# Optimization experiments

Hardware: AMD Instinct MI355X
Metric: run time of the kernel (lower is better)

## Reference

```python
import math
import jax
import jax.numpy as jnp
from jax import lax

D_MODEL = 1024
BATCH = 4
SEQ = 8192
DEPTH = 2

GRID_W = 64
CTX_LEN = 256

RW_HEADS = 6
RW_HEAD_DIM = 64
RW_WIDTH = 384
RW_DECAY_LORA = 64
RW_AAA_LORA = 64
RW_GATE_LORA = 128
RW_GN_EPS = 64e-5

S5_GROUPS = 16
S5_GROUP_CH = 16
S5_WIDTH = 256
S5_STATE = 64
S5_DT_MIN = 1e-3
S5_DT_MAX = 1e-1

ML_HEADS = 4
ML_HEAD_DIM = 96
ML_WIDTH = 384
ML_CHUNK = 64
ML_EPS = 1e-5

D_FF = 2816
N_BRANCH = 3
N_MOD = 9
LN_EPS = 1e-5
DEEPNORM_ALPHA = (2.0 * DEPTH) ** 0.25
DEEPNORM_BETA = (8.0 * DEPTH) ** -0.25

CONV_COLS = 3 * RW_WIDTH + 2 * ML_WIDTH
IN_SPLITS = (CONV_COLS, ML_WIDTH, ML_WIDTH, 4 * ML_HEADS, S5_WIDTH, RW_DECAY_LORA, RW_AAA_LORA, RW_GATE_LORA, N_BRANCH * D_MODEL)
IN_WIDTH = CONV_COLS + 2 * ML_WIDTH + 4 * ML_HEADS + S5_WIDTH + RW_DECAY_LORA + RW_AAA_LORA + RW_GATE_LORA + N_BRANCH * D_MODEL


def _split(z, sizes):
    parts, start = [], 0
    for s in sizes:
        parts.append(z[..., start:start + s])
        start += s
    return parts


def _standardize(x, eps):
    xf = x.astype(jnp.float32)
    xc = xf - jnp.mean(xf, axis=-1, keepdims=True)
    return xc * lax.rsqrt(jnp.mean(xc * xc, axis=-1, keepdims=True) + eps)


def _post_norm(x, delta, g, b):
    y = _standardize(DEEPNORM_ALPHA * x + delta, LN_EPS) * g.astype(jnp.float32) + b.astype(jnp.float32)
    return y.astype(x.dtype)


def _modulation(cvec, w, b):
    m = jnp.dot(jax.nn.silu(cvec), w) + b
    return jnp.split(m[..., None, :], N_MOD, axis=-1)


def _swiglu(u, wg, wu, wd):
    return jnp.dot(jax.nn.silu(jnp.dot(u, wg)) * jnp.dot(u, wu), wd)


def _ffn_half(x, shift, scale, gate, wg, wu, wd, g, b):
    u = x * (1.0 + scale) + shift
    return _post_norm(x, 0.5 * gate * _swiglu(u, wg, wu, wd), g, b)


def _conv_grid(z, w):
    b, l, ch = z.shape
    rows = l // GRID_W
    y = lax.conv_general_dilated(z.reshape(b, rows, GRID_W, ch), w[:, :, None, :].astype(z.dtype),
                                 window_strides=(1, 1), padding='SAME',
                                 dimension_numbers=('NHWC', 'HWIO', 'NHWC'), feature_group_count=ch)
    return y.reshape(b, l, ch)


def _conv_seq(z, w):
    wr = w[1].astype(z.dtype)
    zp = jnp.pad(z, ((0, 0), (1, 1), (0, 0)))
    return zp[:, :-2] * wr[0] + zp[:, 1:-1] * wr[1] + zp[:, 2:] * wr[2]


def _rwkv7_scan(r, w, k, v, kk, a, s0, reverse):
    def step(s, inp):
        r_t, w_t, k_t, v_t, kk_t, a_t = inp
        sa = jnp.einsum('bhvk,bhk->bhv', s, kk_t)
        s = s * w_t[:, :, None, :] - sa[..., None] * (kk_t * a_t)[:, :, None, :] + v_t[..., None] * k_t[:, :, None, :]
        return s, jnp.einsum('bhvk,bhk->bhv', s, r_t)
    xs = tuple(jnp.moveaxis(t, 1, 0) for t in (r, w, k, v, kk, a))
    s_fin, ys = lax.scan(step, s0, xs, reverse=reverse)
    return jnp.moveaxis(ys, 0, 1), s_fin


def _rwkv7_branch(r, k, v, w_dn, a_dn, g_dn, p, init):
    b, l, _ = r.shape
    f32 = jnp.float32
    hd = lambda t: t.astype(f32).reshape(b, l, RW_HEADS, RW_HEAD_DIM)
    rh, vh = hd(r), hd(v)
    kk = hd(k * p['rw_k_k'])
    kk = kk * lax.rsqrt(jnp.maximum(jnp.sum(kk * kk, axis=-1, keepdims=True), 1e-24))
    g = jnp.dot(jax.nn.sigmoid(g_dn), p['rw_g_up'])
    r_k = p['rw_r_k'].astype(f32)
    y_sum, bonus, finals = None, None, []
    for d, rev in enumerate((False, True)):
        w_log = -jax.nn.softplus(-(p['rw_w0'][d] + jnp.dot(jnp.tanh(w_dn), p['rw_w_up'][d]))) - 0.5
        decay = jnp.exp(-jnp.exp(w_log.astype(f32)))
        a = jax.nn.sigmoid(p['rw_a0'][d] + jnp.dot(a_dn, p['rw_a_up'][d]))
        k_d = hd(k * (1.0 + (a - 1.0) * p['rw_k_a']))
        s0 = jnp.zeros((b, RW_HEADS, RW_HEAD_DIM, RW_HEAD_DIM), f32) if init is None else init[d]
        y_d, s_d = _rwkv7_scan(rh, hd(decay), k_d, vh, kk, hd(a), s0, rev)
        bonus_d = jnp.sum(rh * k_d * r_k, axis=-1, keepdims=True) * vh
        y_sum = y_d if y_sum is None else y_sum + y_d
        bonus = bonus_d if bonus is None else bonus + bonus_d
        finals.append(s_d)
    y = _standardize(y_sum, RW_GN_EPS).reshape(b, l, RW_WIDTH) * p['rw_gn_g'].astype(f32) + p['rw_gn_b'].astype(f32)
    y = (y + bonus.reshape(b, l, RW_WIDTH)) * g
    return y.astype(r.dtype), finals


def _diag_combine(e1, e2):
    a1, b1 = e1
    a2, b2 = e2
    return a1 * a2, a2 * b1 + b2


def _s5_direction(ug, a_re, a_im, log_dt, b_re, b_im, c_re, c_im, x0, reverse):
    f32 = jnp.float32
    lam = lax.complex(jnp.minimum(a_re.astype(f32), -1e-4), a_im.astype(f32))
    a_bar = jnp.exp(lam * jnp.exp(log_dt.astype(f32))[:, None])
    b_bar = ((a_bar - 1.0) / lam)[..., None] * lax.complex(b_re.astype(f32), b_im.astype(f32))
    bu = jnp.einsum('blgh,gnh->blgn', ug.astype(jnp.complex64), b_bar)
    if reverse:
        bu = bu[:, ::-1]
    if x0 is not None:
        bu = bu.at[:, 0].add(a_bar * x0)
    a_seq = jnp.broadcast_to(a_bar, (1,) + bu.shape[1:])
    _, xs = lax.associative_scan(_diag_combine, (a_seq, bu), axis=1)
    y = jnp.einsum('blgn,ghn->blgh', xs, lax.complex(c_re.astype(f32), c_im.astype(f32))).real
    if reverse:
        y = y[:, ::-1]
    return y, xs[:, -1]


def _s5_branch(u, p, init):
    b, l, _ = u.shape
    f32 = jnp.float32
    ug = u.astype(f32).reshape(b, l, S5_GROUPS, S5_GROUP_CH)
    y = ug * p['s5_d'].astype(f32).reshape(S5_GROUPS, S5_GROUP_CH)
    finals = []
    for d, rev in enumerate((False, True)):
        y_d, x_d = _s5_direction(ug, p['s5_a_re'][d], p['s5_a_im'][d], p['s5_log_dt'][d],
                                 p['s5_b_re'][d], p['s5_b_im'][d], p['s5_c_re'][d], p['s5_c_im'][d],
                                 None if init is None else init[d], rev)
        y = y + y_d
        finals.append(x_d)
    y = jax.nn.gelu(y.reshape(b, l, S5_WIDTH))
    y = y * jax.nn.sigmoid(jnp.dot(y, p['s5_glu_w'].astype(f32)) + p['s5_glu_b'].astype(f32))
    return y.astype(u.dtype), finals


def _mlstm_direction(q, k, v, ig, fg, state0, reverse):
    if reverse:
        q, k, v, ig, fg = (t[:, ::-1] for t in (q, k, v, ig, fg))
    b, l, h, dh = q.shape
    nc = l // ML_CHUNK

    def chunks(t):
        t = t.reshape((b, nc, ML_CHUNK) + t.shape[2:])
        return jnp.moveaxis(jnp.moveaxis(t, 1, 0), 3, 2)

    lower_tri = jnp.tril(jnp.ones((ML_CHUNK, ML_CHUNK), dtype=bool))

    def step(carry, inp):
        c_prev, n_prev, m_prev = carry
        qc, kc, vc, ic, fc = inp
        bcum = jnp.cumsum(fc, axis=-1)
        logd = jnp.where(lower_tri, bcum[..., :, None] - bcum[..., None, :] + ic[..., None, :], -jnp.inf)
        log_inter = bcum + m_prev[..., None]
        m = jnp.maximum(log_inter, jnp.max(logd, axis=-1))
        inter = jnp.exp(log_inter - m)
        s = jnp.einsum('bhjd,bhsd->bhjs', qc, kc) * jnp.exp(logd - m[..., None])
        num = inter[..., None] * jnp.einsum('bhvk,bhjk->bhjv', c_prev, qc) + jnp.einsum('bhjs,bhsv->bhjv', s, vc)
        den = inter * jnp.einsum('bhk,bhjk->bhj', n_prev, qc) + jnp.sum(s, axis=-1)
        hc = num / jnp.maximum(jnp.abs(den), jnp.exp(-m))[..., None]
        b_last = bcum[..., -1]
        log_w = b_last[..., None] - bcum + ic
        m_new = jnp.maximum(b_last + m_prev, jnp.max(log_w, axis=-1))
        wgt = jnp.exp(log_w - m_new[..., None])
        dec = jnp.exp(b_last + m_prev - m_new)
        c_new = dec[..., None, None] * c_prev + jnp.einsum('bhs,bhsv,bhsk->bhvk', wgt, vc, kc)
        n_new = dec[..., None] * n_prev + jnp.einsum('bhs,bhsk->bhk', wgt, kc)
        return (c_new, n_new, m_new), hc

    state, hs = lax.scan(step, state0, tuple(chunks(t) for t in (q, k, v, ig, fg)))
    hs = jnp.moveaxis(jnp.moveaxis(hs, 2, 3), 0, 1).reshape(b, l, h, dh)
    if reverse:
        hs = hs[:, ::-1]
    return hs, state


def _mlstm_branch(q, k, v, o, gl, p, init):
    b, l, _ = q.shape
    f32 = jnp.float32
    hd = lambda t: t.astype(f32).reshape(b, l, ML_HEADS, ML_HEAD_DIM)
    qh = hd(jax.nn.silu(q))
    kh = hd(jax.nn.silu(k)) * (ML_HEAD_DIM ** -0.5)
    vh = hd(v)
    gates = gl.astype(f32).reshape(b, l, 2, 2, ML_HEADS) + p['ml_gate_b'].astype(f32)
    h_sum, finals = None, []
    for d, rev in enumerate((False, True)):
        if init is None:
            s0 = (jnp.zeros((b, ML_HEADS, ML_HEAD_DIM, ML_HEAD_DIM), f32),
                  jnp.zeros((b, ML_HEADS, ML_HEAD_DIM), f32),
                  jnp.zeros((b, ML_HEADS), f32))
        else:
            s0 = init[d]
        h_d, s_d = _mlstm_direction(qh, kh, vh, gates[:, :, d, 0], jax.nn.log_sigmoid(gates[:, :, d, 1]), s0, rev)
# ... rest of the reference not shown
```

## Files before the change

### kernel.hip

```cpp
#include <hip/hip_runtime.h>
#include <hip/hip_cooperative_groups.h>
#include <cstdio>
namespace cg = cooperative_groups;

typedef unsigned short bf16_t;
typedef _Float16 hf;
typedef hf hf4 __attribute__((ext_vector_type(4)));
typedef hf hf8 __attribute__((ext_vector_type(8)));
typedef __attribute__((ext_vector_type(8))) short bf16x8;
typedef __attribute__((ext_vector_type(4))) float f32x4;
typedef unsigned int u32x4 __attribute__((ext_vector_type(4)));

#define M_LAT 32768
#define M_ALL 33792
#define NTHR 256
#define LDS_BYTES 73728
#define ALPHA 1.41421356237f

#define W_GU0 0
#define W_D0 5767168
#define W_GU1 8650752
#define W_D1 14417920
#define W_IN 17301504
#define W_WUP0 23740416
// ... 392 lines not shown
    f32x4 acc[4][4]; ZERO_ACC(acc)
    gemm_main(p.U + (size_t)m0 * 1024, 1024, p.W + W_IN + (size_t)(2704 + tn * 128) * 1024, 1024, 1024, acc, lds);
    EPI_BEGIN(m0, tn * 128)
      Z[(size_t)row * 256 + col] = (hf)val;
    EPI_END
  }
}
__device__ __forceinline__ void ph_z_ml(const P& p, char* lds) {
  EPI_VARS
  hf* Z = ML_Z(p); float* GL = ML_GL(p);
  const int Mt = 264;
  STREAM_BEGIN(Mt, 13, 13, (p.U + (size_t)(tm * 128) * 1024), (p.W + W_IN + (size_t)(1152 + tn * 128) * 1024), 1024, 1024, 1024)
    const int m0 = tm * 128;
    if (tn < 12) {
      EPI_BEGIN(m0, tn * 128)
        Z[(size_t)row * 1536 + col] = (hf)val;
      EPI_END
    } else {
      EPI_BEGIN(m0, 0)
        if (col < 16) GL[(size_t)row * 16 + col] = val;
      EPI_END
    }
  STREAM_END
}

template <int which>
__device__ __forceinline__ void ph_conv(const P& p, int l) {
  constexpr int nch = which == 0 ? 144 : 96;
  constexpr int ldin = which == 0 ? 1152 : 1536;
  constexpr int cbase = which == 0 ? 0 : 1152;
  const hf* Zin = which == 0 ? RW_ZRW(p) : ML_Z(p);
  const float* cw = p.in[12] + (size_t)l * 9 * 1920;
  const unsigned total = (unsigned)(M_ALL / 4) * nch;
  for (unsigned idx = blockIdx.x * NTHR + get_tid(); idx < (total + 63u) / 64u * 64u; idx += gridDim.x * NTHR) {
    const bool act = idx < total;
    const int tg = act ? (int)(idx / (unsigned)nch) : 0; const int ch = act ? (int)(idx % (unsigned)nch) : 0; const int c0 = ch * 8;
    const int m0 = tg * 4;
    float o[4][8];
#pragma unroll
    for (int t = 0; t < 4; ++t)
#pragma unroll
      for (int i = 0; i < 8; ++i) o[t][i] = 0.f;
    const bool lat = m0 < M_LAT;
    const int bb = m0 >> 13, tt = lat ? (m0 & 8191) : ((m0 - M_LAT) & 255);
    const int gr = tt >> 6, gc0 = lat ? (tt & 63) : tt;
    const int ncol = lat ? 64 : 256;
#pragma unroll
    for (int dr = -1; dr <= 1; ++dr) {
      const int rr = gr + dr;
      const bool rowok = lat ? (rr >= 0 && rr < 128) : (dr == 0);
      if (!rowok) continue;
      const float* w = cw + ((dr + 1) * 3) * 1920 + cbase + c0;
      float wv[3][8];
#pragma unroll
      for (int k = 0; k < 3; ++k) { const float4 a = *(const float4*)(w + k * 1920), b = *(const float4*)(w + k * 1920 + 4);
        wv[k][0] = a.x; wv[k][1] = a.y; wv[k][2] = a.z; wv[k][3] = a.w; wv[k][4] = b.x; wv[k][5] = b.y; wv[k][6] = b.z; wv[k][7] = b.w; }
      const int mrow = lat ? ((bb << 13) + rr * 64) : (m0 - gc0);
#pragma unroll
      for (int cc = 0; cc < 6; ++cc) {
        const int col = gc0 - 1 + cc;
        if (col < 0 || col >= ncol) continue;
        const hf8 z = *(const hf8*)(Zin + (size_t)(mrow + col) * ldin + c0);
        float zf[8];
#pragma unroll
        for (int i = 0; i < 8; ++i) zf[i] = (float)z[i];
#pragma unroll
        for (int t = 0; t < 4; ++t) {
          const int k = cc - t;
          if (k >= 0 && k < 3) {
#pragma unroll
            for (int i = 0; i < 8; ++i) o[t][i] += zf[i] * wv[k][i];
          }
        }
      }
    }
#pragma unroll
    for (int t = 0; t < 4; ++t) {
      const int m = m0 + t;
      if (which == 0) {
        const bool isk = act && (c0 >= 384) && (c0 < 768);
        float kkv[8]; float ss = 0.f;
        if (isk) {
          const float* kkw = p.in[18] + (size_t)l * 384 + (c0 - 384);
#pragma unroll
          for (int i = 0; i < 8; ++i) { kkv[i] = o[t][i] * kkw[i]; ss += kkv[i] * kkv[i]; }
        } else {
#pragma unroll
          for (int i = 0; i < 8; ++i) kkv[i] = 0.f;
        }
        ss += __shfl_xor(ss, 1); ss += __shfl_xor(ss, 2); ss += __shfl_xor(ss, 4);
        if (act) {
          hf8 ov;
#pragma unroll
          for (int i = 0; i < 8; ++i) ov[i] = (hf)o[t][i];
          *(hf8*)(RW_RKV(p) + (size_t)m * 1152 + c0) = ov;
          if (isk) {
            const float rn = rsqrtf(fmaxf(ss, 1e-24f));
            hf8 kv;
#pragma unroll
            for (int i = 0; i < 8; ++i) kv[i] = (hf)(kkv[i] * rn);
            *(hf8*)(RW_KK(p) + (size_t)m * 384 + (c0 - 384)) = kv;
          }
        }
      } else if (act) {
        const float sc = c0 >= 384 ? 0.10206207261596575f : 1.f;
        hf8 ov;
#pragma unroll
        for (int i = 0; i < 8; ++i) ov[i] = (hf)(siluf_(o[t][i]) * sc);
        *(hf8*)(ML_QK(p) + (size_t)m * 768 + c0) = ov;
      }
    }
  }
}

__device__ __forceinline__ void ph_lora(const P& p, int l, char* lds) {
  EPI_VARS
  hf* ZRW = RW_ZRW(p); const hf* RKV = RW_RKV(p); const bf16_t* LA = RW_LA(p); const hf* KK = RW_KK(p);
  hf* KD = RW_KD(p); hf* KA = RW_KA(p);
  const int Mt = 264;
  for (int it = 0;; ++it) {
    int tm, q; if (!tile_map(it, Mt, 15, 15, tm, q)) break; const int job = q / 3, tn = q % 3; const int m0 = tm * 128, n0 = tn * 128;
    f32x4 acc[4][4]; ZERO_ACC(acc)
    if (job < 2) {
      const int d = job;
      gemm_small_t<1>(LA + (size_t)m0 * 256, 256, p.W + (d ? W_WUP1 : W_WUP0) + (size_t)n0 * 64, 64, acc, lds);
      const float* w0 = p.in[13] + (size_t)(l * 2 + d) * 384;
#pragma unroll
      for (int m = 0; m < 4; ++m) {
        const int row = m0 + wr * 64 + m * 16 + fr;
#pragma unroll
        for (int n = 0; n < 4; ++n) {
          const int cb = n0 + wc * 64 + n * 16 + fq * 4;
          const float4 wv = *(const float4*)(w0 + cb);
          const float wa[4] = {wv.x, wv.y, wv.z, wv.w};
          hf4 o;
#pragma unroll
          for (int j = 0; j < 4; ++j) { const float e = sigmoidf_(wa[j] + acc[m][n][j]) * 0.6065306597126334f; o[j] = (hf)(1.f - __expf(-e)); }
          *(hf4*)(ZRW + (size_t)row * 1152 + d * 384 + cb) = o;
        }
      }
    } else if (job < 4) {
      const int d = job - 2;
      gemm_small_t<1>(LA + (size_t)m0 * 256 + 64, 256, p.W + (d ? W_AUP1 : W_AUP0) + (size_t)n0 * 64, 64, acc, lds);
      const float* a0 = p.in[15] + (size_t)(l * 2 + d) * 384; const float* kaw = p.in[19] + (size_t)l * 384;
#pragma unroll
      for (int m = 0; m < 4; ++m) {
        const int row = m0 + wr * 64 + m * 16 + fr;
#pragma unroll
        for (int n = 0; n < 4; ++n) {
          const int cb = n0 + wc * 64 + n * 16 + fq * 4;
          const float4 av = *(const float4*)(a0 + cb), kv = *(const float4*)(kaw + cb);
          const float aa[4] = {av.x, av.y, av.z, av.w}, ka_[4] = {kv.x, kv.y, kv.z, kv.w};
          const hf4 k4 = *(const hf4*)(RKV + (size_t)row * 1152 + 384 + cb), kk4 = *(const hf4*)(KK + (size_t)row * 384 + cb);
          hf4 okd, oka;
#pragma unroll
          for (int j = 0; j < 4; ++j) { const float a = sigmoidf_(aa[j] + acc[m][n][j]); okd[j] = (hf)((float)k4[j] * (1.f + (a - 1.f) * ka_[j])); oka[j] = (hf)((float)kk4[j] * a); }
          *(hf4*)(KD + ((size_t)d * M_ALL + row) * 384 + cb) = okd;
          *(hf4*)(KA + ((size_t)d * M_ALL + row) * 384 + cb) = oka;
        }
      }
    } else {
      gemm_small_t<2>(LA + (size_t)m0 * 256 + 128, 256, p.W + W_GUP + (size_t)n0 * 128, 128, acc, lds);
#pragma unroll
      for (int m = 0; m < 4; ++m) {
        const int row = m0 + wr * 64 + m * 16 + fr;
#pragma unroll
        for (int n = 0; n < 4; ++n) {
          const int cb = n0 + wc * 64 + n * 16 + fq * 4;
          hf4 o; o[0] = (hf)acc[m][n][0]; o[1] = (hf)acc[m][n][1]; o[2] = (hf)acc[m][n][2]; o[3] = (hf)acc[m][n][3];
          *(hf4*)(ZRW + (size_t)row * 1152 + 768 + cb) = o;
        }
      }
    }
  }
}

typedef float f32x2 __attribute__((ext_vector_type(2)));
#define RW_CH 16
#define RW_BUF 21504
__device__ __forceinline__ void rw_cvt_store(char* dst, uint4 q) {
  const hf8 h = __builtin_bit_cast(hf8, q);
  f32x4 a, b;
  a[0] = (float)h[0]; a[1] = (float)h[1]; a[2] = (float)h[2]; a[3] = (float)h[3];
  b[0] = (float)h[4]; b[1] = (float)h[5]; b[2] = (float)h[6]; b[3] = (float)h[7];
  *(f32x4*)dst = a; *(f32x4*)(dst + 16) = b;
}
__device__ __forceinline__ void ph_rwscan(const P& p, char* lds) {
  const hf* ZRW = RW_ZRW(p); hf* RKV = RW_RKV(p); const hf* KK = RW_KK(p);
  const int tid = get_tid(), lane = tid & 63, wid = tid >> 6;
  char* pbuf = lds + 3 * RW_BUF + wid * 2048;
  char* ybuf = lds + 3 * RW_BUF + 8192;
  for (int t = blockIdx.x; t < 192; t += gridDim.x) {
    const int rqq = t & 3, h = (t >> 2) % 6, b = (t / 24) & 3, d = t / 96;
    const int rsub = lane >> 4, g = lane & 15; const int rl = wid * 4 + rsub;
    const int sgn = d ? -1 : 1;
    const bool grpA = tid < 128; const int t2 = tid & 127;
    const int sstep = t2 >> 3, sseg = t2 & 7;
    const hf* g0 = grpA ? (RKV + h * 64 + sseg * 8) : (RW_KD(p) + (size_t)d * M_ALL * 384 + h * 64 + sseg * 8);
    const size_t ld0 = grpA ? 1152 : 384;
    const hf* g1 = grpA ? (KK + h * 64 + sseg * 8) : (RW_KA(p) + (size_t)d * M_ALL * 384 + h * 64 + sseg * 8);
    const hf* g2 = grpA ? (ZRW + d * 384 + h * 64 + sseg * 8) : (RKV + 768 + h * 64 + rqq * 16 + (t2 & 1) * 8);
    const int s2 = grpA ? sstep : (t2 >> 1);
    const bool has2 = grpA || t2 < 32;
    const int o0 = (grpA ? 0 : 12288) + sstep * 256 + sseg * 32;
    const int o1 = (grpA ? 4096 : 16384) + sstep * 256 + sseg * 32;
    const int o2 = grpA ? (8192 + sstep * 256 + sseg * 32) : (20480 + (t2 >> 1) * 64 + (t2 & 1) * 32);
    hf* g_y = d == 0 ? (RKV + 384 + h * 64 + rqq * 16 + (tid & 1) * 8) : (RW_YR(p) + h * 64 + rqq * 16 + (tid & 1) * 8);
    const int ldy = d == 0 ? 1152 : 384;
    uint4 q0, q1, q2;
#define RW_M0(pp) ((pp) < 256 ? (M_LAT + b * 256 + (d ? 255 - (pp) : (pp))) : (b * 8192 + (d ? 8447 - (pp) : (pp) - 256)))
#define RW_GLOAD(c) { const int mb_ = RW_M0((c) * RW_CH); const size_t mm = (size_t)(mb_ + sgn * sstep); \
      q0 = *(const uint4*)(g0 + mm * ld0); q1 = *(const uint4*)(g1 + mm * 384); \
      if (has2) { const size_t m2 = (size_t)(mb_ + sgn * s2); q2 = *(const uint4*)(g2 + m2 * 1152); } }
#define RW_SSTORE(c) { char* bb_ = lds + ((c) % 3) * RW_BUF; rw_cvt_store(bb_ + o0, q0); rw_cvt_store(bb_ + o1, q1); if (has2) rw_cvt_store(bb_ + o2, q2); }
    f32x2 S01 = (f32x2){0.f, 0.f}, S23 = (f32x2){0.f, 0.f};
    RW_GLOAD(0) RW_SSTORE(0)
    RW_GLOAD(1) RW_SSTORE(1)
    __syncthreads();
    const int NCH = 8448 / RW_CH;
    for (int c = 0; c < NCH; ++c) {
      if (c + 2 < NCH) RW_GLOAD(c + 2)
      if (c > 0 && tid < 32) {
        const int mb_ = RW_M0((c - 1) * RW_CH); const size_t mv = (size_t)(mb_ + sgn * (tid >> 1));
        *(uint4*)(g_y + mv * ldy) = *(const uint4*)(ybuf + ((c - 1) & 1) * 512 + tid * 16);
      }
      const char* cb = lds + (c % 3) * RW_BUF + g * 16;
      const char* vb = lds + (c % 3) * RW_BUF + 20480 + rl * 4;
      f32x4 R4[RW_CH], K4[RW_CH], D4[RW_CH], KD4[RW_CH], KA4[RW_CH]; float VV[RW_CH];
#define RW_LDS(s_) { R4[s_] = *(const f32x4*)(cb + (s_) * 256); K4[s_] = *(const f32x4*)(cb + 4096 + (s_) * 256); D4[s_] = *(const f32x4*)(cb + 8192 + (s_) * 256); \
        KD4[s_] = *(const f32x4*)(cb + 12288 + (s_) * 256); KA4[s_] = *(const f32x4*)(cb + 16384 + (s_) * 256); VV[s_] = *(const float*)(vb + (s_) * 64); }
      RW_LDS(0) RW_LDS(1) RW_LDS(2)
#pragma unroll
      for (int s = 0; s < RW_CH; ++s) {
        if (s + 3 < RW_CH) RW_LDS(s + 3)
        const f32x4 r4 = R4[s], k4 = K4[s], d4 = D4[s], kd4 = KD4[s], ka4 = KA4[s]; const float vv = VV[s];
        const f32x2 k01 = {k4[0], k4[1]}, k23 = {k4[2], k4[3]}, d01 = {d4[0], d4[1]}, d23 = {d4[2], d4[3]};
        const f32x2 kd01 = {kd4[0], kd4[1]}, kd23 = {kd4[2], kd4[3]}, ka01 = {ka4[0], ka4[1]}, ka23 = {ka4[2], ka4[3]};
        const f32x2 r01 = {r4[0], r4[1]}, r23 = {r4[2], r4[3]};
        const f32x2 sa2 = __builtin_elementwise_fma(S23, k23, S01 * k01);
        float sa = sa2[0] + sa2[1];
        sa = rowsum16(sa);
        const f32x2 vv2 = {vv, vv}; const f32x2 nsa = {-sa, -sa};
        f32x2 T01 = __builtin_elementwise_fma(-S01, d01, S01), T23 = __builtin_elementwise_fma(-S23, d23, S23);
        T01 = __builtin_elementwise_fma(vv2, kd01, T01); T23 = __builtin_elementwise_fma(vv2, kd23, T23);
        S01 = __builtin_elementwise_fma(nsa, ka01, T01); S23 = __builtin_elementwise_fma(nsa, ka23, T23);
        const f32x2 y2 = __builtin_elementwise_fma(S23, r23, S01 * r01);
        *(float*)(pbuf + (((s & 7) * 4 + rsub) * 16 + g) * 4) = y2[0] + y2[1];
        if ((s & 7) == 7) {
          if (lane < 32) {
            const char* pr = pbuf + lane * 64;
            const f32x4 a0 = *(const f32x4*)(pr), a1 = *(const f32x4*)(pr + 16), a2 = *(const f32x4*)(pr + 32), a3 = *(const f32x4*)(pr + 48);
            const f32x4 sm = (a0 + a1) + (a2 + a3);
            const float y = (sm[0] + sm[1]) + (sm[2] + sm[3]);
            *(hf*)(ybuf + (c & 1) * 512 + (((s >> 3) * 8 + (lane >> 2)) * 16 + wid * 4 + (lane & 3)) * 2) = (hf)y;
          }
        }
      }
      if (c + 2 < NCH) RW_SSTORE(c + 2)
      __syncthreads();
    }
    if (tid < 32) {
      const int mb_ = RW_M0((NCH - 1) * RW_CH); const size_t mv = (size_t)(mb_ + sgn * (tid >> 1));
      *(uint4*)(g_y + mv * ldy) = *(const uint4*)(ybuf + ((NCH - 1) & 1) * 512 + tid * 16);
    }
    __syncthreads();
  }
}

__device__ __forceinline__ void ph_rwpost(const P& p, int l) {
  const hf* ZRW = RW_ZRW(p); const hf* RKV = RW_RKV(p); const hf* YR = RW_YR(p);
  const int lane = get_tid() & 63, wid = get_tid() >> 6;
  const int nw = gridDim.x * 4;
  for (int t = blockIdx.x * 4 + wid; t < M_ALL * 6; t += nw) {
    const int m = t / 6, h = t % 6; const int c = h * 64 + lane;
    const float ys = (float)RKV[(size_t)m * 1152 + 384 + c] + (float)YR[(size_t)m * 384 + c];
    const float mean = wavesum(ys) * (1.f / 64.f);
    const float xc = ys - mean;
    const float var = wavesum(xc * xc) * (1.f / 64.f);
    float y = xc * rsqrtf(var + 64e-5f) * p.in[21][(size_t)l * 384 + c] + p.in[22][(size_t)l * 384 + c];
    const float r = (float)RKV[(size_t)m * 1152 + c], v = (float)RKV[(size_t)m * 1152 + 768 + c];
    const float rk = p.in[20][(size_t)l * 384 + c];
    const float kd0 = (float)RW_KD(p)[(size_t)m * 384 + c], kd1 = (float)RW_KD(p)[((size_t)M_ALL + m) * 384 + c];
    const float bs = wavesum(r * (kd0 + kd1) * rk);
    y = (y + bs * v) * (float)ZRW[(size_t)m * 1152 + 768 + c];
    p.Y[(size_t)m * 1024 + c] = f2bf(y);
  }
}

struct S5C { float ar, ai; float br[16], bi[16]; };
__device__ __forceinline__ void s5_consts(const P& p, int l, int d, int g, int n, S5C& c) {
  const int ig = (l * 2 + d) * 16 + g;
  const float lr = fminf(p.in[23][(size_t)ig * 64 + n], -1e-4f), li = p.in[24][(size_t)ig * 64 + n];
  const float dt = expf(p.in[25][ig]);
  const float mag = expf(lr * dt);
  c.ar = mag * cosf(li * dt); c.ai = mag * sinf(li * dt);
  const float nr = c.ar - 1.f, ni = c.ai; const float den = 1.f / (lr * lr + li * li);
  const float cr = (nr * lr + ni * li) * den, ci = (ni * lr - nr * li) * den;
  const float* bre = p.in[26] + ((size_t)ig * 64 + n) * 16; const float* bim = p.in[27] + ((size_t)ig * 64 + n) * 16;
#pragma unroll
  for (int h = 0; h < 16; ++h) { const float xr = bre[h], xi = bim[h]; c.br[h] = cr * xr - ci * xi; c.bi[h] = cr * xi + ci * xr; }
}
__device__ __forceinline__ int s5_m0(int b, int tc) { return tc < 128 ? b * 8192 + tc * 64 : M_LAT + b * 256 + (tc - 128) * 64; }
__device__ __forceinline__ int chain_pos(int d, int tc) { return d == 0 ? (tc < 128 ? tc + 4 : tc - 128) : (tc < 128 ? 131 - tc : 131 - tc); }
__device__ __forceinline__ void ph_s5_pass(const P& p, int l, int pass, char* lds, int vb, int nvb) {
  const int tid = get_tid(), lane = tid & 63, wid = tid >> 6, fr = lane & 15, fq = lane >> 4;
  float* ub = (float*)(lds + wid * 8448);
  char* xs = lds + wid * 8448 + 4096;
  const hf* Z = S5_ZH(p); float2* E = S5_E(p); const float2* X = S5_X(p); bf16_t* YG = S5_YG(p);
  const int nw = nvb * 4;
  for (int t = vb * 4 + wid; t < 4 * 132 * 16; t += nw) {
    const int g = t & 15, tc = (t >> 4) % 132, b = t / (16 * 132);
    const int m0 = s5_m0(b, tc);
#pragma unroll
    for (int i = 0; i < 4; ++i) { const int e = lane + i * 64; const int tok = e >> 2, q = e & 3;
      const hf4 zv = *(const hf4*)(Z + (size_t)(m0 + tok) * 256 + g * 16 + q * 4);
      *(float4*)(ub + tok * 16 + q * 4) = make_float4((float)zv[0], (float)zv[1], (float)zv[2], (float)zv[3]); }
    f32x4 yacc[4];
#pragma unroll
    for (int i = 0; i < 4; ++i) yacc[i] = (f32x4){0.f, 0.f, 0.f, 0.f};
    for (int d = 0; d < 2; ++d) {
      S5C c; s5_consts(p, l, d, g, lane, c);
      const int cp = chain_pos(d, tc);
      const size_t sidx = (((size_t)(d * 4 + b) * 132 + cp) * 16 + g) * 64 + lane;
      float xr = 0.f, xi = 0.f;
      hf8 cf[4];
      if (pass == 3) {
        float2 x0 = X[sidx]; xr = x0.x; xi = x0.y;
        const int ig = (l * 2 + d) * 16 + g;
#pragma unroll
        for (int ks = 0; ks < 4; ++ks) {
          const int c0 = ks * 32 + fq * 8;
          const float* src_ = (c0 < 64 ? p.in[28] : p.in[29]) + ((size_t)ig * 16 + fr) * 64 + (c0 & 63);
          const float sg = c0 < 64 ? 1.f : -1.f;
          const float4 v0 = *(const float4*)src_, v1 = *(const float4*)(src_ + 4);
          cf[ks][0] = (hf)(sg * v0.x); cf[ks][1] = (hf)(sg * v0.y); cf[ks][2] = (hf)(sg * v0.z); cf[ks][3] = (hf)(sg * v0.w);
          cf[ks][4] = (hf)(sg * v1.x); cf[ks][5] = (hf)(sg * v1.y); cf[ks][6] = (hf)(sg * v1.z); cf[ks][7] = (hf)(sg * v1.w);
        }
      }
#pragma unroll 1
      for (int jb = 0; jb < 4; ++jb) {
        const int tb = d ? 3 - jb : jb;
#pragma unroll 4
        for (int jj = 0; jj < 16; ++jj) {
          const int t16 = d ? 15 - jj : jj;
          const float* u = ub + (tb * 16 + t16) * 16;
          float br = 0.f, bi = 0.f;
#pragma unroll
          for (int h = 0; h < 16; ++h) { const float uv = u[h]; br += c.br[h] * uv; bi += c.bi[h] * uv; }
          const float nr = c.ar * xr - c.ai * xi + br, ni = c.ar * xi + c.ai * xr + bi;
          xr = nr; xi = ni;
          if (pass == 3) { *(hf*)(xs + t16 * 272 + lane * 2) = (hf)xr; *(hf*)(xs + t16 * 272 + 128 + lane * 2) = (hf)xi; }
        }
        if (pass == 3) {
          f32x4 acc = (f32x4){0.f, 0.f, 0.f, 0.f};
#pragma unroll
          for (int ks = 0; ks < 4; ++ks) {
            const hf8 af = *(const hf8*)(xs + fr * 272 + ks * 64 + fq * 16);
            acc = __builtin_amdgcn_mfma_f32_16x16x32_f16(af, cf[ks], acc, 0, 0, 0);
          }
#pragma unroll
          for (int i = 0; i < 4; ++i) if (i == tb) yacc[i] += acc;
        }
      }
      if (pass == 1) E[sidx] = make_float2(xr, xi);
    }
    if (pass == 3) {
      const float dsk = p.in[30][(size_t)l * 256 + g * 16 + fr];
#pragma unroll
      for (int i = 0; i < 4; ++i)
#pragma unroll
        for (int j = 0; j < 4; ++j) {
          const int tok = i * 16 + fq * 4 + j;
          float y = yacc[i][j] + dsk * ub[tok * 16 + fr];
          const float inner = 0.7978845608028654f * (y + 0.044715f * y * y * y);
          y = 0.5f * y * (1.f + tanhf_(inner));
          YG[(size_t)(m0 + tok) * 256 + g * 16 + fr] = f2bf(y);
        }
    }
  }
}
__device__ __forceinline__ void ph_s5_carry(const P& p, int l, int vb, int nvb) {
  float2* E = S5_E(p); float2* X = S5_X(p);
  for (int t = vb * NTHR + get_tid(); t < 8192; t += nvb * NTHR) {
    const int n = t & 63, g = (t >> 6) & 15, b = (t >> 10) & 3, d = t >> 12;
    const int ig = (l * 2 + d) * 16 + g;
    const float lr = fminf(p.in[23][(size_t)ig * 64 + n], -1e-4f), li = p.in[24][(size_t)ig * 64 + n];
    const float dt = expf(p.in[25][ig]);
    const float mag = expf(lr * dt * 64.f);
    float ar = expf(lr * dt) * cosf(li * dt), ai = expf(lr * dt) * sinf(li * dt);
#pragma unroll
    for (int i = 0; i < 6; ++i) { const float r2 = ar * ar - ai * ai, i2 = 2.f * ar * ai; ar = r2; ai = i2; }
    (void)mag;
    float xr = 0.f, xi = 0.f;
    const size_t base = (((size_t)(d * 4 + b) * 132) * 16 + g) * 64 + n;
    for (int cp0 = 0; cp0 < 132; cp0 += 12) {
      float2 ev[12];
#pragma unroll
      for (int u = 0; u < 12; ++u) ev[u] = E[base + (size_t)(cp0 + u) * 1024];
#pragma unroll
      for (int u = 0; u < 12; ++u) {
        X[base + (size_t)(cp0 + u) * 1024] = make_float2(xr, xi);
        const float nr = ar * xr - ai * xi + ev[u].x, ni = ar * xi + ai * xr + ev[u].y;
        xr = nr; xi = ni;
      }
    }
  }
}
__device__ __forceinline__ void ph_glu(const P& p, int l, char* lds, int vb, int nvb) {
  EPI_VARS
  const bf16_t* YG = S5_YG(p);
  const int Mt = 264;
  const float* gb = p.in[32] + (size_t)l * 256;
  for (int it = 0;; ++it) {
    int tm, tn; if (!tile_map_v(vb, nvb, it, Mt, 2, 2, tm, tn)) break; const int m0 = tm * 128, n0 = tn * 128;
    f32x4 acc[4][4]; ZERO_ACC(acc)
    gemm_main(YG + (size_t)m0 * 256, 256, p.W + W_GLU + (size_t)n0 * 256, 256, 256, acc, lds);
    EPI_BEGIN(m0, n0)
      const float y = bf2f(YG[(size_t)row * 256 + col]);
      p.Y[(size_t)row * 1024 + 384 + col] = f2bf(y * sigmoidf_(val + gb[col]));
    EPI_END
  }
}

__device__ __forceinline__ void sub_barrier(unsigned* cnt, unsigned target) {
  asm volatile("s_waitcnt vmcnt(0)" ::: "memory");
  __syncthreads();
  if (__builtin_amdgcn_workitem_id_x() == 0) {
    __builtin_amdgcn_fence(__ATOMIC_RELEASE, "agent");
    asm volatile("s_waitcnt vmcnt(0)" ::: "memory");
    __hip_atomic_fetch_add(cnt, 1u, __ATOMIC_RELAXED, __HIP_MEMORY_SCOPE_AGENT);
    unsigned sp = 0;
    while (__hip_atomic_load(cnt, __ATOMIC_RELAXED, __HIP_MEMORY_SCOPE_AGENT) < target) { __builtin_amdgcn_s_sleep(2); if (++sp > (1u << 22)) break; }
    __builtin_amdgcn_fence(__ATOMIC_ACQUIRE, "agent");
    asm volatile("s_waitcnt vmcnt(0)" ::: "memory");
  }
  __syncthreads();
}
__device__ __forceinline__ void ph_s5_stage(const P& p, int l, char* lds, int vb, int nvb) {
  unsigned* cnt = p.bar + 3584;
  const unsigned base = (unsigned)(l * 4) * (unsigned)nvb;
  ph_z_s5(p, lds, vb, nvb);            sub_barrier(cnt, base + 1u * nvb);
  ph_s5_pass(p, l, 1, lds, vb, nvb);   sub_barrier(cnt, base + 2u * nvb);
  ph_s5_carry(p, l, vb, nvb);          sub_barrier(cnt, base + 3u * nvb);
  ph_s5_pass(p, l, 3, lds, vb, nvb);   sub_barrier(cnt, base + 4u * nvb);
  ph_glu(p, l, lds, vb, nvb);
}

__device__ __forceinline__ float logsigf_(float x) { return fminf(x, 0.f) - log1pf(__expf(-fabsf(x))); }
__device__ __forceinline__ void ml_gates(const P& p, int l, int d, int h, int m0, int lane, float& bcum, float& ic) {
  const int tok = d ? 63 - lane : lane;
  const float* gl = ML_GL(p) + (size_t)(m0 + tok) * 16;
  const float* gb = p.in[33] + (size_t)(l * 2 + d) * 8;
  ic = gl[d * 8 + h] + gb[h];
  float f = logsigf_(gl[d * 8 + 4 + h] + gb[4 + h]);
#pragma unroll
  for (int o = 1; o < 64; o <<= 1) { float v = __shfl_up(f, o); if (lane >= o) f += v; }
  bcum = f;
}
__device__ __forceinline__ void ml_gates2(const P& p, int l, int d, int h, int m0, int lane, float& bc, float& ic, float& tot) {
  const float* gl = ML_GL(p) + (size_t)(m0 + lane) * 16;
  const float* gb = p.in[33] + (size_t)(l * 2 + d) * 8;
  ic = gl[d * 8 + h] + gb[h];
  const float f0 = logsigf_(gl[d * 8 + 4 + h] + gb[4 + h]);
  float f = f0;
#pragma unroll
  for (int o = 1; o < 64; o <<= 1) { float v = __shfl_up(f, o); if (lane >= o) f += v; }
  tot = __shfl(f, 63);
  bc = d ? (tot - f + f0) : f;
}
#define MLQ 208
#define MLS 144
__device__ __forceinline__ void ph_ml_a(const P& p, int l, char* lds) {
  char* vt = lds; char* kt = lds + 13824; float* wg = (float*)(lds + 27648);
  const int tid = get_tid(), lane = tid & 63, wid = tid >> 6, fr = lane & 15, fq = lane >> 4;
  const hf* QK = ML_QK(p); const hf* Z = ML_Z(p);
  for (int t = blockIdx.x; t < 4224; t += gridDim.x) {
    const int tc = t % 132, h = (t / 132) & 3, b = (t / 528) & 3, d = t / 2112;
    const int m0 = s5_m0(b, tc); const int cp = chain_pos(d, tc);
    const size_t task = ((size_t)((d * 4 + b) * 4 + h)) * 132 + cp;
    if (wid == 0) {
      float bc, ic, tot; ml_gates2(p, l, d, h, m0, lane, bc, ic, tot);
      const float lw = tot - bc + ic;
      float mx = lw;
      for (int o = 32; o > 0; o >>= 1) mx = fmaxf(mx, __shfl_xor(mx, o));
      wg[lane] = __expf(lw - mx);
      if (lane == 0) { ML_SC(p)[task * 2] = mx; ML_SC(p)[task * 2 + 1] = tot; }
    }
    __syncthreads();
    for (int e = tid; e < 64 * 12; e += NTHR) {
      const int tok = e & 63, q = e >> 6;
      const hf8 kv = *(const hf8*)(QK + (size_t)(m0 + tok) * 768 + 384 + h * 96 + q * 8);
      const hf8 vv = *(const hf8*)(Z + (size_t)(m0 + tok) * 1536 + 768 + h * 96 + q * 8);
      const float w = wg[tok];
#pragma unroll
      for (int i = 0; i < 8; ++i) {
        *(hf*)(kt + (q * 8 + i) * MLS + tok * 2) = kv[i];
        *(hf*)(vt + (q * 8 + i) * MLS + tok * 2) = (hf)((float)vv[i] * w);
      }
    }
    __syncthreads();
    float* dc = ML_DC(p) + task * 9216;
#pragma unroll 1
    for (int bi = 0; bi < 9; ++bi) {
      const int idx = wid * 9 + bi; const int mb = idx / 6, nb = idx % 6;
      f32x4 acc = (f32x4){0.f, 0.f, 0.f, 0.f};
#pragma unroll
      for (int ks = 0; ks < 2; ++ks) {
        const hf8 af = *(const hf8*)(vt + (mb * 16 + fr) * MLS + ks * 64 + fq * 16);
        const hf8 bf = *(const hf8*)(kt + (nb * 16 + fr) * MLS + ks * 64 + fq * 16);
        acc = __builtin_amdgcn_mfma_f32_16x16x32_f16(af, bf, acc, 0, 0, 0);
      }
#pragma unroll
      for (int j = 0; j < 4; ++j) dc[(mb * 16 + fq * 4 + j) * 96 + nb * 16 + fr] = acc[j];
    }
    if (tid < 96) {
      float s = 0.f;
      for (int j = 0; j < 64; ++j) s += wg[j] * (float)*(const hf*)(kt + tid * MLS + j * 2);
      ML_DN(p)[task * 96 + tid] = s;
    }
    __syncthreads();
  }
}
__device__ __forceinline__ void ph_ml_b(const P& p) {
  float* DC = ML_DC(p); float* DN = ML_DN(p); const float* SC = ML_SC(p); float* MP = ML_MP(p);
  for (int t = blockIdx.x * NTHR + get_tid(); t < 32 * 9312; t += gridDim.x * NTHR) {
    const int chain = t / 9312, e = t % 9312;
    float cur = 0.f, mprev = 0.f;
    for (int cp0 = 0; cp0 < 132; cp0 += 12) {
      float dl[12], ml_[12], bl_[12];
#pragma unroll
      for (int u = 0; u < 12; ++u) {
        const size_t task = (size_t)chain * 132 + cp0 + u;
        dl[u] = e < 9216 ? DC[task * 9216 + e] : DN[task * 96 + (e - 9216)];
        ml_[u] = SC[task * 2]; bl_[u] = SC[task * 2 + 1];
      }
#pragma unroll
      for (int u = 0; u < 12; ++u) {
        const size_t task = (size_t)chain * 132 + cp0 + u;
        float* slot = e < 9216 ? DC + task * 9216 + e : DN + task * 96 + (e - 9216);
        *slot = cur;
        if (e == 0) MP[task] = mprev;
        const float mnew = fmaxf(bl_[u] + mprev, ml_[u]);
        cur = __expf(bl_[u] + mprev - mnew) * cur + __expf(ml_[u] - mnew) * dl[u];
        mprev = mnew;
      }
    }
  }
}
__device__ __forceinline__ void ph_ml_c(const P& p, int l, char* lds) {
  char* qs = lds; char* ks = lds + 13312; char* vt = lds + 26624; char* cs = lds + 40448; char* ps = lds + 60416;
  float* fl = (float*)(lds + 69632);
  float* bc = fl; float* icv = fl + 128; float* mr = fl + 256; float* inter = fl + 320; float* den = fl + 384; float* nq = fl + 448; float* nst = fl + 512;
  const int tid = get_tid(), lane = tid & 63, wid = tid >> 6, fr = lane & 15, fq = lane >> 4;
  const hf* QK = ML_QK(p); const hf* Z = ML_Z(p);
  const int ntc = (l == 1) ? 128 : 132;
  for (int t = blockIdx.x; t < 16 * ntc; t += gridDim.x) {
    const int tc = t % ntc, h = (t / ntc) & 3, b = t / (4 * ntc);
    const int m0 = s5_m0(b, tc);
    for (int e = tid; e < 64 * 12; e += NTHR) {
      const int tok = e & 63, q = e >> 6;
      *(hf8*)(qs + tok * MLQ + q * 16) = *(const hf8*)(QK + (size_t)(m0 + tok) * 768 + h * 96 + q * 8);
      *(hf8*)(ks + tok * MLQ + q * 16) = *(const hf8*)(QK + (size_t)(m0 + tok) * 768 + 384 + h * 96 + q * 8);
      const hf8 vv = *(const hf8*)(Z + (size_t)(m0 + tok) * 1536 + 768 + h * 96 + q * 8);
#pragma unroll
      for (int i = 0; i < 8; ++i) *(hf*)(vt + (q * 8 + i) * MLS + tok * 2) = vv[i];
    }
    if (wid < 2) { float bcv, ic, tot; ml_gates2(p, l, wid, h, m0, lane, bcv, ic, tot); bc[wid * 64 + lane] = bcv; icv[wid * 64 + lane] = ic; }
    f32x4 hs[6];
#pragma unroll
    for (int n = 0; n < 6; ++n) hs[n] = (f32x4){0.f, 0.f, 0.f, 0.f};
    for (int d = 0; d < 2; ++d) {
      const int cp = chain_pos(d, tc);
      const size_t task = ((size_t)((d * 4 + b) * 4 + h)) * 132 + cp;
      const float mprev = ML_MP(p)[task];
      __syncthreads();
      {
        const float* cg = ML_DC(p) + task * 9216;
        for (int e = tid; e < 96 * 24; e += NTHR) {
          const int v = e / 24, q = e % 24;
          const float4 c4 = *(const float4*)(cg + v * 96 + q * 4);
          hf4 o; o[0] = (hf)c4.x; o[1] = (hf)c4.y; o[2] = (hf)c4.z; o[3] = (hf)c4.w;
          *(hf4*)(cs + v * MLQ + q * 8) = o;
        }
        if (tid < 96) nst[tid] = ML_DN(p)[task * 96 + tid];
      }
      const float* bcd = bc + d * 64; const float* icd = icv + d * 64;
      if (tid < 64) {
        const int j = tid; const float bj = bcd[j];
        float mx = bj + mprev;
        if (d == 0) { for (int s = 0; s <= j; ++s) mx = fmaxf(mx, bj - bcd[s] + icd[s]); }
        else { for (int s = j; s < 64; ++s) mx = fmaxf(mx, bj - bcd[s] + icd[s]); }
        mr[j] = mx; inter[j] = __expf(bj + mprev - mx);
      }
      __syncthreads();
      if (tid < 64) {
        float s1 = 0.f;
        for (int k = 0; k < 96; ++k) s1 += nst[k] * (float)*(const hf*)(qs + tid * MLQ + k * 2);
        nq[tid] = s1;
      }
      {
        f32x4 sacc[4];
#pragma unroll
        for (int n = 0; n < 4; ++n) sacc[n] = (f32x4){0.f, 0.f, 0.f, 0.f};
#pragma unroll
        for (int kk = 0; kk < 3; ++kk) {
          const hf8 af = *(const hf8*)(qs + (wid * 16 + fr) * MLQ + kk * 64 + fq * 16);
#pragma unroll
          for (int n = 0; n < 4; ++n) {
            const hf8 bf = *(const hf8*)(ks + (n * 16 + fr) * MLQ + kk * 64 + fq * 16);
            sacc[n] = __builtin_amdgcn_mfma_f32_16x16x32_f16(af, bf, sacc[n], 0, 0, 0);
          }
        }
        float rs[4] = {0.f, 0.f, 0.f, 0.f};
#pragma unroll
        for (int n = 0; n < 4; ++n) {
          const int s = n * 16 + fr; const float bs = bcd[s] - icd[s];
#pragma unroll
          for (int jj = 0; jj < 4; ++jj) {
            const int j = wid * 16 + fq * 4 + jj;
            const bool valid = d == 0 ? (s <= j) : (s >= j);
            const float val = valid ? sacc[n][jj] * __expf(bcd[j] - bs - mr[j]) : 0.f;
            rs[jj] += val;
            *(hf*)(ps + j * MLS + s * 2) = (hf)val;
          }
        }
        __syncthreads();
#pragma unroll
        for (int jj = 0; jj < 4; ++jj) {
          const float r = rowsum16(rs[jj]);
          const int j = wid * 16 + fq * 4 + jj;
          if (fr == 0) den[j] = inter[j] * nq[j] + r;
        }
      }
      f32x4 acc[6];
#pragma unroll
      for (int n = 0; n < 6; ++n) acc[n] = (f32x4){0.f, 0.f, 0.f, 0.f};
#pragma unroll
      for (int kk = 0; kk < 3; ++kk) {
        const hf8 af = *(const hf8*)(qs + (wid * 16 + fr) * MLQ + kk * 64 + fq * 16);
#pragma unroll
        for (int n = 0; n < 6; ++n) {
          const hf8 bf = *(const hf8*)(cs + (n * 16 + fr) * MLQ + kk * 64 + fq * 16);
          acc[n] = __builtin_amdgcn_mfma_f32_16x16x32_f16(af, bf, acc[n], 0, 0, 0);
        }
      }
#pragma unroll
      for (int jj = 0; jj < 4; ++jj) { const float it = inter[wid * 16 + fq * 4 + jj];
#pragma unroll
        for (int n = 0; n < 6; ++n) acc[n][jj] *= it; }
#pragma unroll
      for (int kk = 0; kk < 2; ++kk) {
        const hf8 af = *(const hf8*)(ps + (wid * 16 + fr) * MLS + kk * 64 + fq * 16);
// ... 244 lines not shown
```

Baseline: 10.05 ms.

## Compute S5 input projection B*u with MFMA per 16-token block

Replaces the per-step scalar 16-term dot products that form B*u in the S5 recurrence with a batched fp16 MFMA over each 16-token block, storing the results in a per-wave LDS buffer that the sequential scan then reads. The discretised B coefficients are scaled by 1024 before the fp16 cast to keep small values representable, and the scale is undone when the results are read. This doubles per-wave LDS use, recomputes the eigenvalue terms for four state indices per lane, and lowers the precision of the input projection to fp16, and if the LDS layout overlaps other per-wave regions it could be a correctness risk.

```diff
diff --git a/kernel.hip b/kernel.hip
--- a/kernel.hip
+++ b/kernel.hip
@@ -718,10 +718,18 @@
 }
 __device__ __forceinline__ int s5_m0(int b, int tc) { return tc < 128 ? b * 8192 + tc * 64 : M_LAT + b * 256 + (tc - 128) * 64; }
 __device__ __forceinline__ int chain_pos(int d, int tc) { return d == 0 ? (tc < 128 ? tc + 4 : tc - 128) : (tc < 128 ? 131 - tc : 131 - tc); }
+__device__ __forceinline__ void s5_cf(const P& p, int ig, int n, float dt, float& ar, float& ai, float& cr, float& ci) {
+  const float lr = fminf(p.in[23][(size_t)ig * 64 + n], -1e-4f), li = p.in[24][(size_t)ig * 64 + n];
+  const float mag = expf(lr * dt);
+  ar = mag * cosf(li * dt); ai = mag * sinf(li * dt);
+  const float nr = ar - 1.f, ni = ai; const float den = 1.f / (lr * lr + li * li);
+  cr = (nr * lr + ni * li) * den; ci = (ni * lr - nr * li) * den;
+}
 __device__ __forceinline__ void ph_s5_pass(const P& p, int l, int pass, char* lds, int vb, int nvb) {
   const int tid = get_tid(), lane = tid & 63, wid = tid >> 6, fr = lane & 15, fq = lane >> 4;
-  float* ub = (float*)(lds + wid * 8448);
-  char* xs = lds + wid * 8448 + 4096;
+  float* ub = (float*)(lds + wid * 16896);
+  char* xs = lds + wid * 16896 + 4096;
+  float* bu = (float*)(lds + wid * 16896 + 8448);
   const hf* Z = S5_ZH(p); float2* E = S5_E(p); const float2* X = S5_X(p); bf16_t* YG = S5_YG(p);
   const int nw = nvb * 4;
   for (int t = vb * 4 + wid; t < 4 * 132 * 16; t += nw) {
@@ -735,14 +743,34 @@
 #pragma unroll
     for (int i = 0; i < 4; ++i) yacc[i] = (f32x4){0.f, 0.f, 0.f, 0.f};
     for (int d = 0; d < 2; ++d) {
-      S5C c; s5_consts(p, l, d, g, lane, c);
+      const int ig = (l * 2 + d) * 16 + g;
+      const float dt = expf(p.in[25][ig]);
+      float ar, ai, crn, cin_;
+      s5_cf(p, ig, lane, dt, ar, ai, crn, cin_);
+      hf8 bfB[8];
+#pragma unroll
+      for (int q4 = 0; q4 < 4; ++q4) {
+        const int n = q4 * 16 + fr;
+        float a_r, a_i, cr, ci; s5_cf(p, ig, n, dt, a_r, a_i, cr, ci);
+        hf8 re, im;
+        if (fq < 2) {
+          const float* bre = p.in[26] + ((size_t)ig * 64 + n) * 16 + fq * 8; const float* bim = p.in[27] + ((size_t)ig * 64 + n) * 16 + fq * 8;
+          const float4 r0 = *(const float4*)bre, r1 = *(const float4*)(bre + 4), i0 = *(const float4*)bim, i1 = *(const float4*)(bim + 4);
+          const float xr[8] = {r0.x, r0.y, r0.z, r0.w, r1.x, r1.y, r1.z, r1.w}, xi[8] = {i0.x, i0.y, i0.z, i0.w, i1.x, i1.y, i1.z, i1.w};
+#pragma unroll
+          for (int k = 0; k < 8; ++k) { re[k] = (hf)(1024.f * (cr * xr[k] - ci * xi[k])); im[k] = (hf)(1024.f * (cr * xi[k] + ci * xr[k])); }
+        } else {
+#pragma unroll
+          for (int k = 0; k < 8; ++k) { re[k] = (hf)0.f; im[k] = (hf)0.f; }
+        }
+        bfB[q4] = re; bfB[q4 + 4] = im;
+      }
       const int cp = chain_pos(d, tc);
       const size_t sidx = (((size_t)(d * 4 + b) * 132 + cp) * 16 + g) * 64 + lane;
       float xr = 0.f, xi = 0.f;
       hf8 cf[4];
       if (pass == 3) {
         float2 x0 = X[sidx]; xr = x0.x; xi = x0.y;
-        const int ig = (l * 2 + d) * 16 + g;
 #pragma unroll
         for (int ks = 0; ks < 4; ++ks) {
           const int c0 = ks * 32 + fq * 8;
@@ -756,14 +784,29 @@
 #pragma unroll 1
       for (int jb = 0; jb < 4; ++jb) {
         const int tb = d ? 3 - jb : jb;
+        {
+          hf8 au;
+          if (fq < 2) {
+            const float* up = ub + (tb * 16 + fr) * 16 + fq * 8;
+            const float4 u0 = *(const float4*)up, u1 = *(const float4*)(up + 4);
+            au[0] = (hf)u0.x; au[1] = (hf)u0.y; au[2] = (hf)u0.z; au[3] = (hf)u0.w; au[4] = (hf)u1.x; au[5] = (hf)u1.y; au[6] = (hf)u1.z; au[7] = (hf)u1.w;
+          } else {
+#pragma unroll
+            for (int k = 0; k < 8; ++k) au[k] = (hf)0.f;
+          }
+#pragma unroll
+          for (int nb = 0; nb < 8; ++nb) {
+            f32x4 ab = (f32x4){0.f, 0.f, 0.f, 0.f};
+            ab = __builtin_amdgcn_mfma_f32_16x16x32_f16(au, bfB[nb], ab, 0, 0, 0);
+#pragma unroll
+            for (int j = 0; j < 4; ++j) bu[(fq * 4 + j) * 132 + nb * 16 + fr] = ab[j];
+          }
+        }
 #pragma unroll 4
         for (int jj = 0; jj < 16; ++jj) {
           const int t16 = d ? 15 - jj : jj;
-          const float* u = ub + (tb * 16 + t16) * 16;
-          float br = 0.f, bi = 0.f;
-#pragma unroll
-          for (int h = 0; h < 16; ++h) { const float uv = u[h]; br += c.br[h] * uv; bi += c.bi[h] * uv; }
-          const float nr = c.ar * xr - c.ai * xi + br, ni = c.ar * xi + c.ai * xr + bi;
+          const float br = bu[t16 * 132 + lane] * 0.0009765625f, bi = bu[t16 * 132 + 64 + lane] * 0.0009765625f;
+          const float nr = ar * xr - ai * xi + br, ni = ar * xi + ai * xr + bi;
           xr = nr; xi = ni;
           if (pass == 3) { *(hf*)(xs + t16 * 272 + lane * 2) = (hf)xr; *(hf*)(xs + t16 * 272 + 128 + lane * 2) = (hf)xi; }
         }
```

After: 10.04 ms. No clear change (-0.2%).
